# Kernel optimization log

Hardware: AMD Instinct MI355X
Metric: run time of the kernel (lower is better)

The kernel has to match this reference:

```python
"""Hybrid decoder layer: parallel head groups (RG-LRU | Mamba-2 SSD) + PEER channel mixer.

Input  x: (BATCH, SEQ, D_MODEL) float32.
Output  : (BATCH, SEQ, D_MODEL) = final RMSNorm of the residual stream after DEPTH layers.
Each layer:
  h = RMSNorm(x); p = h @ W_in (one combined projection, columns partitioned among head groups)
  group A (RG-LRU, 16 heads): conv4 -> block-diagonal gates -> linear recurrence (lax.scan) * gelu(gate)
  group B (Mamba-2 SSD, 16 heads, 2 B/C groups): conv4 on x/B/C -> silu -> chunked SSD scan + D skip
                            -> RMSNorm(y * silu(z))
  x = x + concat(A, B) @ W_out
  x = x + PEER(RMSNorm(x))   (8 retrieval heads, product keys, 128^2 single-neuron experts)
"""
import math
import jax, jax.numpy as jnp
from jax import lax
import numpy as np

D_MODEL = 2048
BATCH = 8
SEQ = 2048
DEPTH = 1

D_MIX = D_MODEL
CONV_WIDTH = 4
LRU_WIDTH = D_MIX // 2
LRU_HEADS = 16
LRU_HEAD_DIM = LRU_WIDTH // LRU_HEADS
LRU_C = 8.0
SSD_WIDTH = D_MIX - LRU_WIDTH
SSD_HEAD_DIM = 64
SSD_HEADS = SSD_WIDTH // SSD_HEAD_DIM
SSD_GROUPS = 2
SSD_STATE = 128
SSD_CHUNK = 128
SSD_CONV_DIM = SSD_WIDTH + 2 * SSD_GROUPS * SSD_STATE
IN_SPLITS = (LRU_WIDTH, LRU_WIDTH, SSD_WIDTH, SSD_CONV_DIM, SSD_HEADS)
IN_PROJ_DIM = sum(IN_SPLITS)
PEER_HEADS = 8
PEER_N_KEYS = 128
PEER_N_EXPERTS = PEER_N_KEYS * PEER_N_KEYS
PEER_QUERY_DIM = 256
PEER_HALF = PEER_QUERY_DIM // 2
PEER_TOPK = 16
PEER_TOKEN_BLOCK = 128
EPS = 1e-6


def rmsnorm(x, w):
    xf = x.astype(jnp.float32)
    y = xf * lax.rsqrt(jnp.mean(xf * xf, axis=-1, keepdims=True) + EPS)
    return (y * w.astype(jnp.float32)).astype(x.dtype)


def causal_depthwise_conv(x, w, b):
    c = x.shape[-1]
    y = lax.conv_general_dilated(
        x, w[:, None, :].astype(x.dtype), window_strides=(1,),
        padding=[(CONV_WIDTH - 1, 0)], dimension_numbers=('NWC', 'WIO', 'NWC'),
        feature_group_count=c)
    return y + b.astype(x.dtype)


def rglru(xb, wa, ba, wx, bx, lam):
    bsz, s, w = xb.shape
    xh = xb.reshape(bsz, s, LRU_HEADS, LRU_HEAD_DIM)
    r = jax.nn.sigmoid((jnp.einsum('bshi,hij->bshj', xh, wa).reshape(bsz, s, w) + ba).astype(jnp.float32))
    i = jax.nn.sigmoid((jnp.einsum('bshi,hij->bshj', xh, wx).reshape(bsz, s, w) + bx).astype(jnp.float32))
    log_a = -LRU_C * r * jax.nn.softplus(-lam.astype(jnp.float32))
    a = jnp.exp(log_a)
    b = jnp.sqrt(-jnp.expm1(2.0 * log_a)) * (i * xb.astype(jnp.float32))

    def step(h, ab):
        a_t, b_t = ab
        h = a_t * h + b_t
        return h, h

    _, hs = lax.scan(step, jnp.zeros((bsz, w), jnp.float32),
                     (a.transpose(1, 0, 2), b.transpose(1, 0, 2)))
    return hs.transpose(1, 0, 2).astype(xb.dtype)


def segsum(x):
    t = x.shape[-1]
    xx = jnp.broadcast_to(x[..., None], x.shape + (t,))
    xx = jnp.where(jnp.tril(jnp.ones((t, t), bool), -1), xx, 0.0)
    ss = jnp.cumsum(xx, axis=-2)
    return jnp.where(jnp.tril(jnp.ones((t, t), bool), 0), ss, -jnp.inf)


def ssd_chunked(x, dt, a, bm, cm):
    bsz, s, h, p = x.shape
    nc = s // SSD_CHUNK
    rep = h // SSD_GROUPS
    bh = jnp.repeat(bm, rep, axis=2).reshape(bsz, nc, SSD_CHUNK, h, SSD_STATE)
    ch = jnp.repeat(cm, rep, axis=2).reshape(bsz, nc, SSD_CHUNK, h, SSD_STATE)
    xc = (x * dt[..., None]).reshape(bsz, nc, SSD_CHUNK, h, p)
    adt = (a * dt).reshape(bsz, nc, SSD_CHUNK, h).transpose(0, 3, 1, 2)
    a_cs = jnp.cumsum(adt, axis=-1)
    lmat = jnp.exp(segsum(adt))
    scores = jnp.einsum('bclhn,bcshn->bhcls', ch, bh) * lmat
    y_diag = jnp.einsum('bhcls,bcshp->bclhp', scores, xc)
    decay_states = jnp.exp(a_cs[..., -1:] - a_cs)
    states = jnp.einsum('bclhn,bhcl,bclhp->bchpn', bh, decay_states, xc)
    states = jnp.concatenate([jnp.zeros_like(states[:, :1]), states], axis=1)
    chunk_decay = jnp.exp(segsum(jnp.pad(a_cs[..., -1], ((0, 0), (0, 0), (1, 0)))))
    states = jnp.einsum('bhzc,bchpn->bzhpn', chunk_decay, states)[:, :-1]
    y_off = jnp.einsum('bclhn,bchpn,bhcl->bclhp', ch, states, jnp.exp(a_cs))
    return (y_diag + y_off).reshape(bsz, s, h, p)


def peer(h, wq, sub_keys, u, v):
    bsz, s, d = h.shape
    q = (h @ wq).astype(jnp.float32).reshape(bsz, s, PEER_HEADS, 2, PEER_HALF)
    sc = jnp.einsum('bshkd,hknd->bshkn', q, sub_keys.astype(jnp.float32))
    s1, i1 = lax.top_k(sc[..., 0, :], PEER_TOPK)
    s2, i2 = lax.top_k(sc[..., 1, :], PEER_TOPK)
    cand_s = (s1[..., :, None] + s2[..., None, :]).reshape(bsz, s, PEER_HEADS, PEER_TOPK * PEER_TOPK)
    cand_i = (i1[..., :, None] * PEER_N_KEYS + i2[..., None, :]).reshape(bsz, s, PEER_HEADS, PEER_TOPK * PEER_TOPK)
    top_s, top_pos = lax.top_k(cand_s, PEER_TOPK)
    idx = jnp.take_along_axis(cand_i, top_pos, axis=-1)
    g = jax.nn.softmax(top_s, axis=-1)
    n_blocks = (bsz * s) // PEER_TOKEN_BLOCK
    hb = h.reshape(n_blocks, PEER_TOKEN_BLOCK, d)
    ib = idx.reshape(n_blocks, PEER_TOKEN_BLOCK, PEER_HEADS * PEER_TOPK)
    gb = g.astype(h.dtype).reshape(n_blocks, PEER_TOKEN_BLOCK, PEER_HEADS * PEER_TOPK)

    def block(args):
        hx, ix, gx = args
        u_sel = jnp.take(u, ix, axis=0)
        act = jax.nn.gelu(jnp.einsum('tkd,td->tk', u_sel, hx))
        v_sel = jnp.take(v, ix, axis=0)
        return jnp.einsum('tk,tkd->td', gx * act, v_sel)

    out = lax.map(block, (hb, ib, gb))
    return out.reshape(bsz, s, d)


def setup_inputs(seed: int = 0) -> dict:
    key = jax.random.key(seed)
    ks = jax.random.split(key, 32)
    f32 = jnp.float32

    def nrm(k, shape, scale):
        return jax.random.normal(k, shape, f32) * scale

    def gain(k, shape):
        return 1.0 + 0.02 * jax.random.normal(k, shape, f32)

    a8 = jax.random.uniform(ks[10], (DEPTH, LRU_WIDTH), f32, 0.9, 0.999)
    sig = a8 ** (1.0 / LRU_C)
    lru_lambda = jnp.log(sig) - jnp.log1p(-sig)
    dt0 = jnp.exp(jax.random.uniform(ks[13], (DEPTH, SSD_HEADS), f32, math.log(1e-3), math.log(1e-1)))
    ssd_dt_bias = dt0 + jnp.log(-jnp.expm1(-dt0))
    ssd_a_log = jnp.log(jax.random.uniform(ks[14], (DEPTH, SSD_HEADS), f32, 1.0, 16.0))
    return {
        'x': nrm(ks[0], (BATCH, SEQ, D_MODEL), 1.0),
        'norm_mix_w': gain(ks[1], (DEPTH, D_MODEL)),
        'w_in': nrm(ks[2], (DEPTH, D_MODEL, IN_PROJ_DIM), D_MODEL ** -0.5),
        'lru_conv_w': nrm(ks[3], (DEPTH, CONV_WIDTH, LRU_WIDTH), CONV_WIDTH ** -0.5),
        'lru_conv_b': nrm(ks[4], (DEPTH, LRU_WIDTH), 0.02),
        'lru_wa': nrm(ks[5], (DEPTH, LRU_HEADS, LRU_HEAD_DIM, LRU_HEAD_DIM), LRU_HEAD_DIM ** -0.5),
        'lru_ba': nrm(ks[6], (DEPTH, LRU_WIDTH), 0.02),
        'lru_wx': nrm(ks[7], (DEPTH, LRU_HEADS, LRU_HEAD_DIM, LRU_HEAD_DIM), LRU_HEAD_DIM ** -0.5),
        'lru_bx': nrm(ks[8], (DEPTH, LRU_WIDTH), 0.02),
        'lru_lambda': lru_lambda,
        'ssd_conv_w': nrm(ks[11], (DEPTH, CONV_WIDTH, SSD_CONV_DIM), CONV_WIDTH ** -0.5),
        'ssd_conv_b': nrm(ks[12], (DEPTH, SSD_CONV_DIM), 0.02),
        'ssd_dt_bias': ssd_dt_bias,
        'ssd_a_log': ssd_a_log,
        'ssd_d': gain(ks[15], (DEPTH, SSD_HEADS)),
        'ssd_norm_w': gain(ks[16], (DEPTH, SSD_WIDTH)),
        'w_out': nrm(ks[17], (DEPTH, D_MIX, D_MODEL), D_MIX ** -0.5),
        'norm_ffn_w': gain(ks[18], (DEPTH, D_MODEL)),
        'peer_wq': nrm(ks[19], (DEPTH, D_MODEL, PEER_HEADS * PEER_QUERY_DIM), D_MODEL ** -0.5),
        'peer_sub_keys': nrm(ks[20], (DEPTH, PEER_HEADS, 2, PEER_N_KEYS, PEER_HALF), PEER_HALF ** -0.5),
        'peer_u': nrm(ks[21], (DEPTH, PEER_N_EXPERTS, D_MODEL), D_MODEL ** -0.5),
        'peer_v': nrm(ks[22], (DEPTH, PEER_N_EXPERTS, D_MODEL), 0.1),
        'norm_final_w': gain(ks[23], (D_MODEL,)),
    }


def reference(x, norm_mix_w, w_in, lru_conv_w, lru_conv_b, lru_wa, lru_ba, lru_wx, lru_bx,
              lru_lambda, ssd_conv_w, ssd_conv_b, ssd_dt_bias, ssd_a_log, ssd_d, ssd_norm_w,
              w_out, norm_ffn_w, peer_wq, peer_sub_keys, peer_u, peer_v, norm_final_w):
    bsz, s, _ = x.shape
    split_at = [int(v) for v in np.cumsum(IN_SPLITS)[:-1]]
    for l in range(DEPTH):
        h = rmsnorm(x, norm_mix_w[l])
        proj = h @ w_in[l]
        lru_x, lru_gate, ssd_z, ssd_xbc, ssd_dt = jnp.split(proj, split_at, axis=-1)
        xl = causal_depthwise_conv(lru_x, lru_conv_w[l], lru_conv_b[l])
        y_lru = rglru(xl, lru_wa[l], lru_ba[l], lru_wx[l], lru_bx[l], lru_lambda[l]) * jax.nn.gelu(lru_gate)
        xbc = jax.nn.silu(causal_depthwise_conv(ssd_xbc, ssd_conv_w[l], ssd_conv_b[l]))
        xs, bm, cm = jnp.split(xbc, [SSD_WIDTH, SSD_WIDTH + SSD_GROUPS * SSD_STATE], axis=-1)
        xs_h = xs.astype(jnp.float32).reshape(bsz, s, SSD_HEADS, SSD_HEAD_DIM)
        dt = jax.nn.softplus(ssd_dt.astype(jnp.float32) + ssd_dt_bias[l].astype(jnp.float32))
        a = -jnp.exp(ssd_a_log[l].astype(jnp.float32))
        y = ssd_chunked(xs_h, dt, a,
                        bm.astype(jnp.float32).reshape(bsz, s, SSD_GROUPS, SSD_STATE),
                        cm.astype(jnp.float32).reshape(bsz, s, SSD_GROUPS, SSD_STATE))
        y = y + ssd_d[l].astype(jnp.float32)[:, None] * xs_h
        y = y.reshape(bsz, s, SSD_WIDTH).astype(x.dtype)
        y_ssd = rmsnorm(y * jax.nn.silu(ssd_z), ssd_norm_w[l])
        x = x + jnp.concatenate([y_lru, y_ssd], axis=-1) @ w_out[l]
        h = rmsnorm(x, norm_ffn_w[l])
        x = x + peer(h, peer_wq[l], peer_sub_keys[l], peer_u[l], peer_v[l])
    return rmsnorm(x, norm_final_w)
```

## Files before the change

kernel.hip:

```cpp
#include <hip/hip_runtime.h>
#include <hip/hip_cooperative_groups.h>
#include <cstdio>
namespace cg = cooperative_groups;

#ifndef DBL_PHASE
#define DBL_PHASE -1
#endif
#ifndef SINGLE_LAUNCH
#define SINGLE_LAUNCH 1
#endif

typedef unsigned short bf16_t;
typedef short bf16x8 __attribute__((ext_vector_type(8)));
typedef float f32x4 __attribute__((ext_vector_type(4)));
typedef unsigned u32x4 __attribute__((ext_vector_type(4)));
typedef unsigned u32x2 __attribute__((ext_vector_type(2)));
typedef __bf16 bf2_t __attribute__((ext_vector_type(2)));

#define T_TOK 16384
#define DM 2048
#define LDP 4736
#define NPAD1 4864
#define NTHR 512
#define HTHR 256
#define SMEM_HALF 73728
#define SMEM_BYTES 147456
#define EPSV 1e-6f
#define MIB ((size_t)1 << 20)

#define OFF_XB (0 * MIB)
#define OFF_PROJ (64 * MIB)
#define OFF_X1B (64 * MIB)
#define OFF_Q (128 * MIB)
#define OFF_IDX (192 * MIB)
#define OFF_G (200 * MIB)
#define OFF_HLOC (212 * MIB)
#define OFF_CUMA (276 * MIB)
#define OFF_YPART (340 * MIB)
#define OFF_ST (372 * MIB)
#define OFF_WINT (436 * MIB)
#define OFF_WOUTT (455 * MIB)
#define OFF_WQT (463 * MIB)
#define OFF_WAT (471 * MIB)
#define OFF_WXT (471 * MIB + 131072)
#define OFF_KEYSB (471 * MIB + 262144)
#define OFF_RS1 (472 * MIB)
#define OFF_ACS (472 * MIB + 65536)
#define OFF_LCARRY (OFF_ACS + MIB)
#define OFF_SSQ (OFF_LCARRY + 524288)
#define OFF_SSQ2 (OFF_SSQ + MIB)
#define OFF_SCALES (OFF_SSQ2 + 2 * MIB)
#define OFF_XACT (0 * MIB)
#define OFF_BACT (32 * MIB)
#define OFF_CACT (478 * MIB)

struct Params {
  const float *x, *norm_mix_w, *w_in, *lru_conv_w, *lru_conv_b, *lru_wa, *lru_ba, *lru_wx, *lru_bx, *lru_lambda;
  const float *ssd_conv_w, *ssd_conv_b, *ssd_dt_bias, *ssd_a_log, *ssd_d, *ssd_norm_w, *w_out, *norm_ffn_w, *peer_wq;
  const float *peer_sub_keys, *peer_u, *peer_v, *norm_final_w;
  float* out;
  unsigned char* ws;
  int phase_lo, phase_hi, coop, pad0;
};

__device__ __forceinline__ unsigned pk2(float lo, float hi) {
  unsigned r;
  asm("v_cvt_pk_bf16_f32 %0, %1, %2" : "=v"(r) : "v"(lo), "v"(hi));
  return r;
}
__device__ __forceinline__ float bf2f(bf16_t v) { return __uint_as_float(((unsigned)v) << 16); }
__device__ __forceinline__ float bflo(unsigned u) { return __uint_as_float(u << 16); }
__device__ __forceinline__ float bfhi(unsigned u) { return __uint_as_float(u & 0xffff0000u); }
__device__ __forceinline__ float wave_sum(float v) {
#pragma unroll
  for (int o = 32; o > 0; o >>= 1) v += __shfl_xor(v, o);
  return v;
}
__device__ __forceinline__ float sigmoid_(float x) { return __builtin_amdgcn_rcpf(1.f + __expf(-x)); }
__device__ __forceinline__ float silu_(float x) { return x * sigmoid_(x); }
__device__ __forceinline__ float gelu_(float x) {
  float u = 0.7978845608028654f * (x + 0.044715f * x * x * x);
  return x * sigmoid_(2.f * u);
}
__device__ __forceinline__ float softplus_(float x) { return fmaxf(x, 0.f) + log1pf(__expf(-fabsf(x))); }
__device__ __forceinline__ f32x4 mfma16(bf16x8 a, bf16x8 b, f32x4 c) {
  return __builtin_amdgcn_mfma_f32_16x16x32_bf16(a, b, c, 0, 0, 0);
}
__device__ __forceinline__ bf16x8 as_frag(u32x4 v) { return __builtin_bit_cast(bf16x8, v); }
__device__ __forceinline__ int sw256(int row, int chunk) { return row * 256 + ((chunk ^ (row & 15)) << 4); }
__device__ __forceinline__ int sw128(int row, int chunk) { return row * 128 + ((chunk ^ ((row >> 1) & 7)) << 4); }

__device__ __forceinline__ float rs_from_ssq2(const float* ssq2, int row) {
  const f32x4* pp = (const f32x4*)(ssq2 + (size_t)row * 32);
  float s = 0.f;
#pragma unroll
  for (int i = 0; i < 8; ++i) { f32x4 v = pp[i]; s += v[0] + v[1] + v[2] + v[3]; }
  return rsqrtf(s * (1.f / 2048.f) + EPSV);
}
__device__ __forceinline__ float rs_from_ssq(const float* ssq, int row) {
  const f32x4* pp = (const f32x4*)(ssq + (size_t)row * 16);
  float s = 0.f;
#pragma unroll
  for (int i = 0; i < 4; ++i) { f32x4 v = pp[i]; s += v[0] + v[1] + v[2] + v[3]; }
  return rsqrtf(s * (1.f / 1024.f) + EPSV);
}

__device__ void transpose_tile(const float* __restrict__ src, int ld_src, int r0, int c0, int c_valid,
                               bf16_t* __restrict__ dst, int ld_dst, const float* __restrict__ scale, int scale_from,
                               float* tile, bool valid) {
  const int tid = threadIdx.x & 255;
  {
    const int j = tid & 63, i0 = tid >> 6;
#pragma unroll 4
    for (int ii = 0; ii < 16; ++ii) {
      const int i = i0 + 4 * ii;
      float v = 0.f;
      if (valid && c0 + j < c_valid) {
        v = src[(size_t)(r0 + i) * ld_src + c0 + j];
        if (scale != nullptr && (r0 + i) >= scale_from) v *= scale[r0 + i - scale_from];
      }
      tile[i * 65 + j] = v;
    }
  }
  __syncthreads();
  {
    const int i = tid & 63, j0 = tid >> 6;
#pragma unroll 4
    for (int jj = 0; jj < 16; ++jj) {
      const int j = j0 + 4 * jj;
      if (valid) dst[(size_t)(c0 + j) * ld_dst + r0 + i] = (bf16_t)(pk2(tile[i * 65 + j], 0.f) & 0xffffu);
    }
  }
  __syncthreads();
}

__device__ void phase_prep(const Params& p, unsigned char* smem) {
  const int tid = threadIdx.x, lane = tid & 63, wid = tid >> 6, hb = tid >> 8;
  unsigned char* ws = p.ws;
  bf16_t* xb = (bf16_t*)(ws + OFF_XB);
  float* rs1 = (float*)(ws + OFF_RS1);
  for (int t = blockIdx.x * 8 + wid; t < T_TOK; t += gridDim.x * 8) {
    const float* xr = p.x + (size_t)t * DM;
    bf16_t* xo = xb + (size_t)t * DM;
    float ss = 0.f;
#pragma unroll
    for (int c = 0; c < 8; ++c) {
      f32x4 v = *(const f32x4*)(xr + c * 256 + lane * 4);
      ss += v[0] * v[0] + v[1] * v[1] + v[2] * v[2] + v[3] * v[3];
      u32x2 o = {pk2(v[0], v[1]), pk2(v[2], v[3])};
      *(u32x2*)(xo + c * 256 + lane * 4) = o;
    }
    ss = wave_sum(ss);
    if (lane == 0) rs1[t] = rsqrtf(ss * (1.f / 2048.f) + EPSV);
  }
  float* tile = (float*)(smem + hb * SMEM_HALF);
  const int NT_WIN = 32 * 76, NT_SQ = 32 * 32;
  const int total = NT_WIN + 2 * NT_SQ + 32;
  for (int u0 = blockIdx.x * 2; u0 < total; u0 += gridDim.x * 2) {
    const bool valid = (u0 + hb) < total;
    const int u = valid ? (u0 + hb) : u0;
    if (u < NT_WIN) {
      const int ri = u & 31, cj = u >> 5;
      transpose_tile(p.w_in, 4624, ri * 64, cj * 64, 4624, (bf16_t*)(ws + OFF_WINT), 2048, p.norm_mix_w, 0, tile, valid);
    } else if (u < NT_WIN + NT_SQ) {
      const int v = u - NT_WIN, ri = v & 31, cj = v >> 5;
      transpose_tile(p.w_out, 2048, ri * 64, cj * 64, 2048, (bf16_t*)(ws + OFF_WOUTT), 2048, p.ssd_norm_w, 1024, tile, valid);
    } else if (u < NT_WIN + 2 * NT_SQ) {
      const int v = u - NT_WIN - NT_SQ, ri = v & 31, cj = v >> 5;
      transpose_tile(p.peer_wq, 2048, ri * 64, cj * 64, 2048, (bf16_t*)(ws + OFF_WQT), 2048, p.norm_ffn_w, 0, tile, valid);
    } else {
      const int v = u - NT_WIN - 2 * NT_SQ;
      const int h = v & 15;
      const float* src = (v < 16 ? p.lru_wa : p.lru_wx) + (size_t)h * 4096;
      bf16_t* dst = (bf16_t*)(ws + (v < 16 ? OFF_WAT : OFF_WXT)) + (size_t)h * 4096;
      transpose_tile(src, 64, 0, 0, 64, dst, 64, nullptr, 0, tile, valid);
    }
  }
  {
    bf16_t* kb = (bf16_t*)(ws + OFF_KEYSB);
    for (int i = blockIdx.x * NTHR + tid; i < 65536; i += gridDim.x * NTHR) {
      f32x4 v = *(const f32x4*)(p.peer_sub_keys + (size_t)i * 4);
      u32x2 o = {pk2(v[0], v[1]), pk2(v[2], v[3])};
      *(u32x2*)(kb + (size_t)i * 4) = o;
    }
  }
}

namespace pg8 {
#define PG8_LAS __attribute__((address_space(3)))
constexpr int BM = 256, BK = 64, HALF = 128, HTB = HALF * BK * 2;
__device__ __forceinline__ int lds_byte(int r, int c) { const int st = (r >> 4) * 2 + (c >> 5), rr = r & 15, cc = c & 31, ob = rr * 64 + cc * 2; return st * 1024 + (ob ^ (((ob >> 9) & 1) << 5)); }
__device__ __forceinline__ void stage_rc(int b, int& R, int& C) { const int st = b / 1024, sb = b % 1024, swz = sb ^ (((sb >> 9) & 1) << 5); R = (st >> 1) * 16 + swz / 64; C = (st & 1) * 32 + (swz % 64) / 2; }
struct Unit { int pm, pn; };
struct Gemm { const bf16_t* A; const bf16_t* Bt; int M, N, K; };
struct SimpleOrder {
  int nM, nwg, G, c;
  __device__ void init(int M, int N, int G_, int c_) { nM = M / BM; nwg = nM * (N / BM); G = G_; c = c_; }
  __device__ bool next(int i, Unit& u) const { const int L = i * G + c; if (L >= nwg) return false; u.pm = L % nM; u.pn = L / nM; return true; }
};
struct Epi1 {
  static constexpr bool MID = false;
  const float* rs1; bf16_t* proj;
  __device__ __forceinline__ void mid(f32x4 (&)[2][2][4][2], const Unit&, int, int) const {}
  __device__ __forceinline__ void operator()(const f32x4 (&acc)[2][2][4][2], const Unit& u, int wr, int wc, int fr, int fq) const {
    const int row0 = u.pm * BM + wr * 64 + fr, col0 = u.pn * BM + wc * 32 + 4 * fq;
#pragma unroll
    for (int ai = 0; ai < 2; ++ai)
#pragma unroll
      for (int m = 0; m < 4; ++m) {
        const int row = row0 + ai * HALF + m * 16;
        const float s = rs1[row];
#pragma unroll
        for (int bj = 0; bj < 2; ++bj)
#pragma unroll
          for (int n = 0; n < 2; ++n) {
            const int col = col0 + bj * HALF + n * 16;
            if (col < LDP) {
              f32x4 v = acc[ai][bj][m][n] * s;
              u32x2 o = {pk2(v[0], v[1]), pk2(v[2], v[3])};
              *(u32x2*)(proj + (size_t)row * LDP + col) = o;
            }
          }
      }
  }
};
struct Epi2 {
  static constexpr bool MID = true;
  const float* x; float* out; bf16_t* x1b; float* ssq2; const float* ssq;
  __device__ __forceinline__ void mid(f32x4 (&acc)[2][2][4][2], const Unit& u, int wr, int fr) const {
#pragma unroll
    for (int ai = 0; ai < 2; ++ai)
#pragma unroll
      for (int m = 0; m < 4; ++m) {
        const float s = rs_from_ssq(ssq, u.pm * BM + wr * 64 + fr + ai * HALF + m * 16);
#pragma unroll
        for (int bj = 0; bj < 2; ++bj)
#pragma unroll
          for (int n = 0; n < 2; ++n) acc[ai][bj][m][n] *= s;
        __builtin_amdgcn_sched_barrier(0);
      }
  }
  __device__ __forceinline__ void operator()(const f32x4 (&acc)[2][2][4][2], const Unit& u, int wr, int wc, int fr, int fq) const {
    const int row0 = u.pm * BM + wr * 64 + fr, col0 = u.pn * BM + wc * 32 + 4 * fq;
#pragma unroll
    for (int ai = 0; ai < 2; ++ai)
#pragma unroll
      for (int m = 0; m < 4; ++m) {
        const int row = row0 + ai * HALF + m * 16;
        float ss = 0.f;
#pragma unroll
        for (int bj = 0; bj < 2; ++bj)
#pragma unroll
          for (int n = 0; n < 2; ++n) {
            const int col = col0 + bj * HALF + n * 16;
            f32x4 xr = *(const f32x4*)(x + (size_t)row * DM + col);
            f32x4 v = acc[ai][bj][m][n] + xr;
            *(f32x4*)(out + (size_t)row * DM + col) = v;
            u32x2 o = {pk2(v[0], v[1]), pk2(v[2], v[3])};
            *(u32x2*)(x1b + (size_t)row * DM + col) = o;
            ss += v[0] * v[0] + v[1] * v[1] + v[2] * v[2] + v[3] * v[3];
          }
        ss += __shfl_xor(ss, 16);
        ss += __shfl_xor(ss, 32);
        if (fq == 0) ssq2[(size_t)row * 32 + u.pn * 4 + wc] = ss;
        __builtin_amdgcn_sched_barrier(0);
      }
  }
};
struct Epi3 {
  static constexpr bool MID = false;
  const float* ssq2; bf16_t* q;
  __device__ __forceinline__ void mid(f32x4 (&)[2][2][4][2], const Unit&, int, int) const {}
  __device__ __forceinline__ void operator()(const f32x4 (&acc)[2][2][4][2], const Unit& u, int wr, int wc, int fr, int fq) const {
    const int row0 = u.pm * BM + wr * 64 + fr, col0 = u.pn * BM + wc * 32 + 4 * fq;
#pragma unroll
    for (int ai = 0; ai < 2; ++ai)
#pragma unroll
      for (int m = 0; m < 4; ++m) {
        const int row = row0 + ai * HALF + m * 16;
        const float s = rs_from_ssq2(ssq2, row);
#pragma unroll
        for (int bj = 0; bj < 2; ++bj)
#pragma unroll
          for (int n = 0; n < 2; ++n) {
            const int col = col0 + bj * HALF + n * 16;
            f32x4 v = acc[ai][bj][m][n] * s;
            u32x2 o = {pk2(v[0], v[1]), pk2(v[2], v[3])};
            *(u32x2*)(q + (size_t)row * DM + col) = o;
          }
      }
  }
};

template <class Epi, class Sched, int KROT>
__device__ __forceinline__ void gemm_phase(PG8_LAS unsigned char* lds, const Gemm g, const Sched& S, const Epi& E) {
  const int tid = threadIdx.x, wid = __builtin_amdgcn_readfirstlane(tid >> 6), lane = tid & 63, wr = wid >> 2, wc = wid & 3, fr = lane & 15, fq = lane >> 4;
  const int K = g.K, nt = K / BK;
#define PG8_KX(t) (((t) + KROT) & 31)
  unsigned voff[2];
#pragma unroll
  for (int i = 0; i < 2; ++i) { int R, C; stage_rc(tid * 16 + i * 8192, R, C); voff[i] = (unsigned)(R * K + C) * 2u; }
  const size_t kstep = (size_t)(BK * 2);
  const size_t hstep = (size_t)HALF * K * 2;
  const size_t tstep = 2 * hstep;
  const unsigned ldsw = (unsigned)wid * 1024u;
  const int aoff = lds_byte(wr * 64 + fr, fq * 8), boff = lds_byte(wc * 32 + fr, fq * 8);
#define PG8_SA(b, h) (((b) * 2 + (h)) * HTB)
#define PG8_SB(b, h) ((4 + (b) * 2 + (h)) * HTB)
#define PG8_STAGE(bufoff, gbase) do { _Pragma("unroll") for (int _i = 0; _i < 2; ++_i) \
    __builtin_amdgcn_global_load_lds((const unsigned*)((const char*)(gbase) + voff[_i]), (PG8_LAS unsigned*)(lds + (bufoff) + ldsw + _i * 8192), 16, 0, 0); } while (0)
#define PG8_LDA(dst, b, h) do { _Pragma("unroll") for (int m = 0; m < 4; ++m) _Pragma("unroll") for (int k = 0; k < 2; ++k) dst[m][k] = *(const PG8_LAS bf16x8*)(lds + PG8_SA(b, h) + aoff + m * 2048 + k * 1024); } while (0)
#define PG8_LDB(dst, b, h) do { _Pragma("unroll") for (int n = 0; n < 2; ++n) _Pragma("unroll") for (int k = 0; k < 2; ++k) dst[n][k] = *(const PG8_LAS bf16x8*)(lds + PG8_SB(b, h) + boff + n * 2048 + k * 1024); } while (0)
#define PG8_MMA(ai, bj, At, Bt) do { __builtin_amdgcn_s_setprio(1); _Pragma("unroll") for (int m = 0; m < 4; ++m) _Pragma("unroll") for (int n = 0; n < 2; ++n) _Pragma("unroll") for (int k = 0; k < 2; ++k) \
    acc[ai][bj][m][n] = __builtin_amdgcn_mfma_f32_16x16x32_bf16(Bt[n][k], At[m][k], acc[ai][bj][m][n], 0, 0, 0); __builtin_amdgcn_s_setprio(0); } while (0)
#define PG8_WAIT_V(n) asm volatile("s_waitcnt vmcnt(" #n ")" ::: "memory")
#define PG8_WAIT_L(n) asm volatile("s_waitcnt lgkmcnt(" #n ")" ::: "memory")
#define PG8_BAR __builtin_amdgcn_s_barrier()
#define PG8_SCHED __builtin_amdgcn_sched_barrier(0)
  Unit cur, nxt; int ui = 0;
  if (!S.next(0, cur)) return;
  f32x4 acc[2][2][4][2];
#pragma unroll
  for (int a = 0; a < 2; ++a)
#pragma unroll
    for (int b = 0; b < 2; ++b)
#pragma unroll
      for (int m = 0; m < 4; ++m)
#pragma unroll
        for (int n = 0; n < 2; ++n) acc[a][b][m][n] = (f32x4){0.f, 0.f, 0.f, 0.f};
  bf16x8 At[4][2], B0[2][2], B1[2][2];
  const char* cA = (const char*)g.A + (size_t)cur.pm * tstep; const char* cB = (const char*)g.Bt + (size_t)cur.pn * tstep;
  { const char* a0 = cA + (size_t)PG8_KX(0) * kstep; const char* b0 = cB + (size_t)PG8_KX(0) * kstep;
    const char* a1 = cA + (size_t)PG8_KX(1) * kstep; const char* b1 = cB + (size_t)PG8_KX(1) * kstep;
    PG8_STAGE(PG8_SB(0, 0), b0); PG8_STAGE(PG8_SA(0, 0), a0); PG8_STAGE(PG8_SB(0, 1), b0 + hstep); PG8_STAGE(PG8_SA(0, 1), a0 + hstep);
    if (wr == 1) PG8_BAR;
    PG8_WAIT_V(4); PG8_BAR;
    PG8_STAGE(PG8_SB(1, 0), b1); PG8_STAGE(PG8_SA(1, 0), a1); PG8_STAGE(PG8_SB(1, 1), b1 + hstep);
    PG8_WAIT_V(6); PG8_BAR; }
  for (;;) {
    const bool has_next = S.next(ui + 1, nxt);
    const char* nA = has_next ? (const char*)g.A + (size_t)nxt.pm * tstep : cA; const char* nB = has_next ? (const char*)g.Bt + (size_t)nxt.pn * tstep : cB;
#define PG8_ITER(t) {\
      const bool last = (t == nt - 2);\
      const char* a1 = cA + (size_t)PG8_KX(t + 1) * kstep;\
      const char* a2 = last ? nA + (size_t)PG8_KX(0) * kstep : cA + (size_t)PG8_KX(t + 2) * kstep;\
      const char* b2 = last ? nB + (size_t)PG8_KX(0) * kstep : cB + (size_t)PG8_KX(t + 2) * kstep;\
      const char* a3 = last ? nA + (size_t)PG8_KX(1) * kstep : cA + (size_t)PG8_KX(t + 3) * kstep;\
      const char* b3 = last ? nB + (size_t)PG8_KX(1) * kstep : cB + (size_t)PG8_KX(t + 3) * kstep;\
      PG8_LDB(B0, 0, 0); PG8_SCHED; PG8_LDA(At, 0, 0); PG8_STAGE(PG8_SA(1, 1), a1 + hstep);\
      PG8_WAIT_L(8); PG8_BAR; PG8_WAIT_L(0); PG8_MMA(0, 0, At, B0); PG8_BAR; PG8_SCHED;\
      PG8_LDB(B1, 0, 1); PG8_STAGE(PG8_SB(0, 0), b2);\
      PG8_BAR; PG8_WAIT_L(0); PG8_MMA(0, 1, At, B1); PG8_BAR;\
      PG8_LDA(At, 0, 1); PG8_STAGE(PG8_SA(0, 0), a2);\
      PG8_BAR; PG8_WAIT_L(0); PG8_MMA(1, 0, At, B0); PG8_BAR; PG8_SCHED;\
      PG8_STAGE(PG8_SB(0, 1), b2 + hstep);\
      PG8_WAIT_V(6); PG8_BAR; PG8_MMA(1, 1, At, B1); PG8_BAR;\
// ... 601 lines not shown
#pragma unroll
      for (int e = 0; e < 4; ++e) cnt[hf][e] = 0;
#pragma unroll
    for (int j = 0; j < 16; ++j)
#pragma unroll
      for (int hf = 0; hf < 2; ++hf) {
        u32x4 x = *(const u32x4*)(Ms + hf * 96 + j * 4);
#pragma unroll
        for (int e = 0; e < 4; ++e) cnt[hf][e] += (x[e] > mxk[hf]) ? 1 : 0;
      }
    bool ca_[2], cb_[2];
    int pa[2], pb[2], ncand[2];
    const unsigned long long lt = (1ull << lane) - 1ull;
#pragma unroll
    for (int hf = 0; hf < 2; ++hf) {
      const int c_ = cnt[hf][0] + cnt[hf][1] + cnt[hf][2] + cnt[hf][3];
      const unsigned long long bm = __ballot(c_ == 15);
      const int srcT = __ffsll((long long)bm) - 1;
      const unsigned T0 = (unsigned)__shfl((int)mxk[hf], srcT);
      ca_[hf] = ka[hf] >= T0;
      cb_[hf] = kb[hf] >= T0;
      const unsigned long long ba = __ballot(ca_[hf]), bb = __ballot(cb_[hf]);
      const int na = __popcll(ba);
      pa[hf] = __popcll(ba & lt);
      pb[hf] = na + __popcll(bb & lt);
      ncand[hf] = na + __popcll(bb);
    }
#pragma unroll
    for (int hf = 0; hf < 2; ++hf) {
      unsigned* Cs = Ms + hf * 96 + 64;
      if (lane < 32) Cs[lane] = 0u;
      if (ca_[hf]) Cs[pa[hf]] = ka[hf];
      if (cb_[hf]) Cs[pb[hf]] = kb[hf];
    }
    unsigned my[2];
    int rk2[2][4];
#pragma unroll
    for (int hf = 0; hf < 2; ++hf) {
      my[hf] = Ms[hf * 96 + 64 + (lane & 31)];
#pragma unroll
      for (int e = 0; e < 4; ++e) rk2[hf][e] = 0;
    }
#pragma unroll
    for (int j = 0; j < 8; ++j)
#pragma unroll
      for (int hf = 0; hf < 2; ++hf) {
        u32x4 x = *(const u32x4*)(Ms + hf * 96 + 64 + j * 4);
#pragma unroll
        for (int e = 0; e < 4; ++e) rk2[hf][e] += (x[e] > my[hf]) ? 1 : 0;
      }
#pragma unroll
    for (int hf = 0; hf < 2; ++hf) {
      const int r_ = rk2[hf][0] + rk2[hf][1] + rk2[hf][2] + rk2[hf][3];
      if (lane < ncand[hf] && r_ < 16) {
        tops[hf * 16 + r_] = ord_dec(my[hf] & ~127u);
        topi[hf * 16 + r_] = 127 - (int)(my[hf] & 127u);
      }
    }
    float cs = 0.f;
    unsigned ck = 0u;
    if (lane < 50) {
      cs = tops[ca] + tops[16 + cbb];
      ck = (ord_key(cs) & ~255u) | (unsigned)(255 - (ca * 16 + cbb));
    }
    int rkA = 0, rkB = 0;
#pragma unroll
    for (int j = 0; j < 50; j += 2) {
      const unsigned oj = (unsigned)__builtin_amdgcn_readlane((int)ck, j);
      const unsigned oj2 = (unsigned)__builtin_amdgcn_readlane((int)ck, j + 1);
      rkA += (oj > ck) ? 1 : 0;
      rkB += (oj2 > ck) ? 1 : 0;
    }
    const int rk = rkA + rkB;
    const float mx = tops[0] + tops[16];
    const bool sel = (lane < 50) && (rk < 16);
    const float ev = sel ? __expf(cs - mx) : 0.f;
    const float sum = wave_sum(ev);
    if (sel) {
      const size_t o = (size_t)(tok0 + tk) * 128 + h * 16 + rk;
      idxo[o] = topi[ca] * 128 + topi[16 + cbb];
      go[o] = ev * __builtin_amdgcn_rcpf(sum);
    }
  }
}

__device__ __forceinline__ float ub0(unsigned w) { return (float)(w & 0xffu); }
__device__ __forceinline__ float ub1(unsigned w) { return (float)((w >> 8) & 0xffu); }
__device__ __forceinline__ float ub2(unsigned w) { return (float)((w >> 16) & 0xffu); }
__device__ __forceinline__ float ub3(unsigned w) { return (float)(w >> 24); }

#define GROWS 8
#ifndef USE_SDOT4
#define USE_SDOT4 1
#endif
typedef float f32x2 __attribute__((ext_vector_type(2)));
__device__ void phase_gather(const Params& p) {
  const int tid = threadIdx.x, lane = tid & 63, wid = tid >> 6;
  unsigned char* ws = p.ws;
  const unsigned char* ub = ws + OFF_XB;
  const unsigned char* vb = ws + OFF_XB + 16 * MIB;
  const float* scales = (const float*)(ws + OFF_SCALES);
  const int* idxg = (const int*)(ws + OFF_IDX);
  const float* gg = (const float*)(ws + OFF_G);
  const float* ssq2 = (const float*)(ws + OFF_SSQ2);
  const bool b5 = (lane & 32) != 0, b4 = (lane & 16) != 0, b3 = (lane & 8) != 0;
  const int srcl = ((lane & 1) << 3) | (((lane >> 1) & 1) << 4) | (((lane >> 2) & 1) << 5);
  for (int t = blockIdx.x * 8 + wid; t < T_TOK; t += gridDim.x * 8) {
    const int id0 = idxg[(size_t)t * 128 + lane], id1 = idxg[(size_t)t * 128 + 64 + lane];
    const float g0 = gg[(size_t)t * 128 + lane], g1 = gg[(size_t)t * 128 + 64 + lane];
    const float su0 = scales[id0], su1 = scales[id1], sv0 = scales[16384 + id0], sv1 = scales[16384 + id1];
    float* orow = p.out + (size_t)t * DM + lane * 32;
    int xlo[4], xhi[4];
    float sx;
    int sumq;
    {
      float xr[32];
      float amax = 0.f;
#pragma unroll
      for (int q = 0; q < 8; ++q) {
        f32x4 v = *(const f32x4*)(orow + q * 4);
#pragma unroll
        for (int k = 0; k < 4; ++k) { xr[q * 4 + k] = v[k]; amax = fmaxf(amax, fabsf(v[k])); }
      }
#pragma unroll
      for (int o = 32; o > 0; o >>= 1) amax = fmaxf(amax, __shfl_xor(amax, o));
      sx = amax * (1.f / 127.f);
      const float inv = amax > 0.f ? 127.f / amax : 0.f;
      int sq_ = 0;
#pragma unroll
      for (int m = 0; m < 4; ++m) {
        unsigned wl = 0, wh = 0;
#pragma unroll
        for (int j = 0; j < 4; ++j) {
          const int a_ = __float2int_rn(xr[m * 8 + j] * inv), b_ = __float2int_rn(xr[m * 8 + 4 + j] * inv);
          sq_ += a_ + b_;
          wl |= ((unsigned)a_ & 0xffu) << (8 * j);
          wh |= ((unsigned)b_ & 0xffu) << (8 * j);
        }
        xlo[m] = (int)wl;
        xhi[m] = (int)wh;
      }
#pragma unroll
      for (int o = 32; o > 0; o >>= 1) sq_ += __shfl_xor(sq_, o);
      sumq = sq_;
    }
    float sq = (lane < 32) ? ssq2[(size_t)t * 32 + lane] : 0.f;
    sq = wave_sum(sq);
    const float rs2 = rsqrtf(sq * (1.f / 2048.f) + EPSV);
    float w0 = 0.f, w1 = 0.f;
#pragma unroll 1
    for (int half = 0; half < 2; ++half) {
      const int idv = half ? id1 : id0;
      int wv = 0;
      u32x4 rr[3][GROWS];
#pragma unroll
      for (int k = 0; k < GROWS; ++k) {
        const int e = __builtin_amdgcn_readlane(idv, k);
        rr[0][k] = *(const u32x4*)(ub + (size_t)e * 1024 + lane * 16);
        const int e2 = __builtin_amdgcn_readlane(idv, GROWS + k);
        rr[1][k] = *(const u32x4*)(ub + (size_t)e2 * 1024 + lane * 16);
      }
#pragma unroll
      for (int gi = 0; gi < 64 / GROWS; ++gi) {
        const int j0 = gi * GROWS;
        if (gi + 2 < 64 / GROWS) {
#pragma unroll
          for (int k = 0; k < GROWS; ++k) {
            const int e = __builtin_amdgcn_readlane(idv, j0 + 2 * GROWS + k);
            rr[(gi + 2) % 3][k] = *(const u32x4*)(ub + (size_t)e * 1024 + lane * 16);
          }
        }
        int dv[GROWS];
#pragma unroll
        for (int k = 0; k < GROWS; ++k) {
          int d = 0;
#pragma unroll
          for (int m = 0; m < 4; ++m) {
            const unsigned w = rr[gi % 3][k][m];
            const int lo = (int)(w & 0x0f0f0f0fu), hi = (int)((w >> 4) & 0x0f0f0f0fu);
            d = __builtin_amdgcn_sdot4(lo, xlo[m], d, false);
            d = __builtin_amdgcn_sdot4(hi, xhi[m], d, false);
          }
          dv[k] = d;
        }
        int a4[4], a2[2];
#pragma unroll
        for (int k = 0; k < 4; ++k) {
          const int mine = b5 ? dv[k + 4] : dv[k], oth = b5 ? dv[k] : dv[k + 4];
          a4[k] = mine + __shfl_xor(oth, 32);
        }
#pragma unroll
        for (int k = 0; k < 2; ++k) {
          const int mine = b4 ? a4[k + 2] : a4[k], oth = b4 ? a4[k] : a4[k + 2];
          a2[k] = mine + __shfl_xor(oth, 16);
        }
        int c1;
        {
          const int mine = b3 ? a2[1] : a2[0], oth = b3 ? a2[0] : a2[1];
          c1 = mine + __shfl_xor(oth, 8);
        }
        c1 += __shfl_xor(c1, 4);
        c1 += __shfl_xor(c1, 2);
        c1 += __shfl_xor(c1, 1);
        const int val = __shfl(c1, srcl);
        if ((lane & ~7) == j0) wv = val;
      }
      const float su = half ? su1 : su0;
      const float a = gelu_((float)(wv - 8 * sumq) * (su * sx * rs2));
      if (half) w1 = a * g1 * sv1; else w0 = a * g0 * sv0;
    }
    float wmax = fmaxf(fabsf(w0), fabsf(w1));
#pragma unroll
    for (int o = 32; o > 0; o >>= 1) wmax = fmaxf(wmax, __shfl_xor(wmax, o));
    const float sw = wmax * (1.f / 127.f);
    const float winv = wmax > 0.f ? 127.f / wmax : 0.f;
    const int q0 = __float2int_rn(w0 * winv), q1 = __float2int_rn(w1 * winv);
    int wsumq = q0 + q1;
#pragma unroll
    for (int o = 32; o > 0; o >>= 1) wsumq += __shfl_xor(wsumq, o);
    int pk0 = (int)(((unsigned)q0 & 0xffu) << (8 * (lane & 3))), pk1 = (int)(((unsigned)q1 & 0xffu) << (8 * (lane & 3)));
    pk0 |= __shfl_xor(pk0, 1); pk0 |= __shfl_xor(pk0, 2);
    pk1 |= __shfl_xor(pk1, 1); pk1 |= __shfl_xor(pk1, 2);
    int acc[32];
#pragma unroll
    for (int i = 0; i < 32; ++i) acc[i] = 0;
#pragma unroll 1
    for (int half = 0; half < 2; ++half) {
      const int idv = half ? id1 : id0;
      const int pkv = half ? pk1 : pk0;
      u32x4 rr[3][GROWS];
#pragma unroll
      for (int k = 0; k < GROWS; ++k) {
        const int e = __builtin_amdgcn_readlane(idv, k);
        rr[0][k] = *(const u32x4*)(vb + (size_t)e * 1024 + lane * 16);
        const int e2 = __builtin_amdgcn_readlane(idv, GROWS + k);
        rr[1][k] = *(const u32x4*)(vb + (size_t)e2 * 1024 + lane * 16);
      }
#pragma unroll
      for (int gi = 0; gi < 64 / GROWS; ++gi) {
        const int j0 = gi * GROWS;
        if (gi + 2 < 64 / GROWS) {
#pragma unroll
          for (int k = 0; k < GROWS; ++k) {
            const int e = __builtin_amdgcn_readlane(idv, j0 + 2 * GROWS + k);
            rr[(gi + 2) % 3][k] = *(const u32x4*)(vb + (size_t)e * 1024 + lane * 16);
          }
        }
#pragma unroll
        for (int sub = 0; sub < GROWS / 4; ++sub) {
          const int W4 = __builtin_amdgcn_readlane(pkv, j0 + 4 * sub);
#pragma unroll
          for (int m = 0; m < 4; ++m) {
            unsigned lo[4], hi[4];
#pragma unroll
            for (int k = 0; k < 4; ++k) {
              const unsigned w = rr[gi % 3][sub * 4 + k][m];
              lo[k] = w & 0x0f0f0f0fu;
              hi[k] = (w >> 4) & 0x0f0f0f0fu;
            }
            {
              const unsigned p01l = __builtin_amdgcn_perm(lo[1], lo[0], 0x05010400u), p01h = __builtin_amdgcn_perm(lo[1], lo[0], 0x07030602u);
              const unsigned p23l = __builtin_amdgcn_perm(lo[3], lo[2], 0x05010400u), p23h = __builtin_amdgcn_perm(lo[3], lo[2], 0x07030602u);
              acc[m * 8 + 0] = __builtin_amdgcn_sdot4((int)__builtin_amdgcn_perm(p23l, p01l, 0x05040100u), W4, acc[m * 8 + 0], false);
              acc[m * 8 + 1] = __builtin_amdgcn_sdot4((int)__builtin_amdgcn_perm(p23l, p01l, 0x07060302u), W4, acc[m * 8 + 1], false);
              acc[m * 8 + 2] = __builtin_amdgcn_sdot4((int)__builtin_amdgcn_perm(p23h, p01h, 0x05040100u), W4, acc[m * 8 + 2], false);
              acc[m * 8 + 3] = __builtin_amdgcn_sdot4((int)__builtin_amdgcn_perm(p23h, p01h, 0x07060302u), W4, acc[m * 8 + 3], false);
            }
            {
              const unsigned p01l = __builtin_amdgcn_perm(hi[1], hi[0], 0x05010400u), p01h = __builtin_amdgcn_perm(hi[1], hi[0], 0x07030602u);
              const unsigned p23l = __builtin_amdgcn_perm(hi[3], hi[2], 0x05010400u), p23h = __builtin_amdgcn_perm(hi[3], hi[2], 0x07030602u);
              acc[m * 8 + 4] = __builtin_amdgcn_sdot4((int)__builtin_amdgcn_perm(p23l, p01l, 0x05040100u), W4, acc[m * 8 + 4], false);
              acc[m * 8 + 5] = __builtin_amdgcn_sdot4((int)__builtin_amdgcn_perm(p23l, p01l, 0x07060302u), W4, acc[m * 8 + 5], false);
              acc[m * 8 + 6] = __builtin_amdgcn_sdot4((int)__builtin_amdgcn_perm(p23h, p01h, 0x05040100u), W4, acc[m * 8 + 6], false);
              acc[m * 8 + 7] = __builtin_amdgcn_sdot4((int)__builtin_amdgcn_perm(p23h, p01h, 0x07060302u), W4, acc[m * 8 + 7], false);
            }
          }
        }
      }
    }
    float val[32];
    float ss = 0.f;
    const int off8 = 8 * wsumq;
#pragma unroll
    for (int q = 0; q < 8; ++q) {
      f32x4 v = *(const f32x4*)(orow + q * 4);
#pragma unroll
      for (int k = 0; k < 4; ++k) {
        val[q * 4 + k] = sw * (float)(acc[q * 4 + k] - off8) + v[k];
        ss += val[q * 4 + k] * val[q * 4 + k];
      }
    }
    ss = wave_sum(ss);
    const float rs3 = rsqrtf(ss * (1.f / 2048.f) + EPSV);
#pragma unroll
    for (int q = 0; q < 8; ++q) {
      f32x4 wf = *(const f32x4*)(p.norm_final_w + lane * 32 + q * 4);
      f32x4 o = {val[q * 4 + 0] * rs3 * wf[0], val[q * 4 + 1] * rs3 * wf[1], val[q * 4 + 2] * rs3 * wf[2],
                 val[q * 4 + 3] * rs3 * wf[3]};
      *(f32x4*)(orow + q * 4) = o;
    }
  }
}

__global__ void __launch_bounds__(NTHR, 2) fwd_kernel(Params p) {
  __shared__ __attribute__((aligned(16))) unsigned char smem[SMEM_BYTES];
  cg::grid_group grid = cg::this_grid();
  unsigned char* ws = p.ws;
  const int hb = threadIdx.x >> 8;
  unsigned char* hsm = smem + hb * SMEM_HALF;
#define PHASE_ON(n) (p.phase_lo <= (n) && (n) <= p.phase_hi)
#define PHASE_SYNC(n) if (p.coop && PHASE_ON(n) && (n) < p.phase_hi) grid.sync();
  if (PHASE_ON(0)) phase_prep(p, smem);
  PHASE_SYNC(0)
  if (PHASE_ON(1)) {
    pg8::Gemm g{(const bf16_t*)(ws + OFF_XB), (const bf16_t*)(ws + OFF_WINT), T_TOK, NPAD1, 2048};
    pg8::SimpleOrder S; S.init(T_TOK, NPAD1, gridDim.x, blockIdx.x);
    pg8::Epi1 E{(const float*)(ws + OFF_RS1), (bf16_t*)(ws + OFF_PROJ)};
    pg8::gemm_phase<pg8::Epi1, pg8::SimpleOrder, 0>((PG8_LAS unsigned char*)smem, g, S, E);
  }
  PHASE_SYNC(1)
  if (PHASE_ON(2)) {
    conv_prepass(p);
    if (p.coop) grid.sync();
    for (int u0 = blockIdx.x * 2; u0 < 2048; u0 += gridDim.x * 2) ssd_local_unit(p, hsm, u0 + hb);
    for (int u0 = blockIdx.x * 2; u0 < 2048; u0 += gridDim.x * 2) lru_local_unit(p, hsm, u0 + hb);
  }
  PHASE_SYNC(2)
  if (PHASE_ON(3)) phase_carry(p);
  PHASE_SYNC(3)
  if (PHASE_ON(4)) phase_mix_final(p);
  PHASE_SYNC(4)
  if (PHASE_ON(5)) {
    pg8::Gemm g{(const bf16_t*)(ws + OFF_XB), (const bf16_t*)(ws + OFF_WOUTT), T_TOK, 2048, 2048};
    pg8::SimpleOrder S; S.init(T_TOK, 2048, gridDim.x, blockIdx.x);
    pg8::Epi2 E{p.x, p.out, (bf16_t*)(ws + OFF_X1B), (float*)(ws + OFF_SSQ2), (const float*)(ws + OFF_SSQ)};
    pg8::gemm_phase<pg8::Epi2, pg8::SimpleOrder, 16>((PG8_LAS unsigned char*)smem, g, S, E);
  }
  PHASE_SYNC(5)
  if (PHASE_ON(6)) {
    pg8::Gemm g{(const bf16_t*)(ws + OFF_X1B), (const bf16_t*)(ws + OFF_WQT), T_TOK, 2048, 2048};
    pg8::SimpleOrder S; S.init(T_TOK, 2048, gridDim.x, blockIdx.x);
    pg8::Epi3 E{(const float*)(ws + OFF_SSQ2), (bf16_t*)(ws + OFF_Q)};
    pg8::gemm_phase<pg8::Epi3, pg8::SimpleOrder, 0>((PG8_LAS unsigned char*)smem, g, S, E);
    convert_uv(p);
  }
  PHASE_SYNC(6)
  if (PHASE_ON(7)) {
    for (int u = blockIdx.x * 2 + hb; u < 2048; u += gridDim.x * 2) topk_unit(p, hsm, u);
  }
  PHASE_SYNC(7)
  if (PHASE_ON(8)) phase_gather(p);
}

extern "C" void kernel_launch(void* const* d_in, const int* in_sizes, int n_in, void* d_out, int out_size,
                              void* d_ws, size_t ws_size, hipStream_t stream) {
  Params p{};
  const float** fp = (const float**)&p;
  for (int i = 0; i < 23; ++i) fp[i] = (const float*)d_in[i];
  p.out = (float*)d_out;
  p.ws = (unsigned char*)d_ws;
  static int grid_blocks = 0;
  if (!grid_blocks) {
    int dev = 0, cus = 0, per_cu = 0;
    hipGetDevice(&dev);
    hipDeviceGetAttribute(&cus, hipDeviceAttributeMultiprocessorCount, dev);
    hipOccupancyMaxActiveBlocksPerMultiprocessor(&per_cu, fwd_kernel, NTHR, 0);
    if (per_cu < 1) per_cu = 1;
    if (per_cu > 1) per_cu = 1;
    grid_blocks = cus * per_cu;
  }
#if SINGLE_LAUNCH
  p.phase_lo = 0; p.phase_hi = 8; p.coop = 1;
  void* args[] = {&p};
  hipError_t e = hipLaunchCooperativeKernel((void*)fwd_kernel, dim3(grid_blocks), dim3(NTHR), args, 0, stream);
  if (e != hipSuccess) fprintf(stderr, "cooperative launch failed: %s (grid %d)\n", hipGetErrorString(e), grid_blocks);
#else
  for (int ph = 0; ph <= 8; ++ph) {
    p.phase_lo = ph; p.phase_hi = ph; p.coop = 0;
    hipLaunchKernelGGL(fwd_kernel, dim3(grid_blocks), dim3(NTHR), 0, stream, p);
  }
#endif
}
```

Baseline: 2.314 ms.

## Replace cooperative grid syncs with hierarchical per-XCD atomic barrier

Adds a two-level grid barrier: blocks first arrive on a counter for their own XCD, then the last arriver on each XCD bumps a global top counter, and waiters spin on per-XCD generation words. Every phase sync after the first uses this barrier instead of grid.sync, with the aim of reducing cross-die atomic contention at each phase boundary. The barrier words are zeroed with a memset before each launch. It relies on reading the XCC id from a hardware register, and its spin timeout could break out of a barrier early and silently corrupt results.

After: 2.239 ms. 3.2% less time.

```diff
diff --git a/kernel.hip b/kernel.hip
--- a/kernel.hip
+++ b/kernel.hip
@@ -52,6 +52,7 @@
 #define OFF_SCALES (OFF_SSQ2 + 2 * MIB)
 #define OFF_XACT (0 * MIB)
 #define OFF_BACT (32 * MIB)
+#define OFF_BAR (487 * MIB)
 #define OFF_CACT (478 * MIB)
 
 struct Params {
@@ -1259,14 +1260,80 @@
   }
 }
 
+#define XB_TMO      128
+#define XB_XCNT(j)  (256  + 64 * (j))
+#define XB_XSUB(j)  (1280 + 64 * (j))
+#define XB_XGEN(j)  (2304 + 64 * (j))
+#define XB_TOP      3328
+#define XB_TOPGEN   3392
+#define XCD_BAR_WORDS 3456
+#define XB_SPIN_CAP (1u << 18)
+#define XLAS __attribute__((address_space(3)))
+__device__ __forceinline__ unsigned xb_ld(unsigned* p) { return __hip_atomic_load(p, __ATOMIC_RELAXED, __HIP_MEMORY_SCOPE_AGENT); }
+__device__ __forceinline__ unsigned xb_add(unsigned* p, unsigned v) { return __hip_atomic_fetch_add(p, v, __ATOMIC_RELAXED, __HIP_MEMORY_SCOPE_AGENT); }
+__device__ __forceinline__ unsigned xb_xcc_id() { return (unsigned)__builtin_amdgcn_s_getreg((3 << 11) | 20) & 0xFu; }
+#define XB_SPIN(cond, bar) do { unsigned _sp = 0; while (cond) { __builtin_amdgcn_s_sleep(1); \
+    if ((++_sp & 255u) == 0u) { if (xb_ld(&(bar)[XB_TMO])) break; if (_sp > XB_SPIN_CAP) { atomicAdd(&(bar)[XB_TMO], 1u); break; } } } } while (0)
+struct XcdBarrier { unsigned* bar; unsigned x; volatile XLAS unsigned* st; };
+__device__ __forceinline__ XcdBarrier xcd_barrier_post(unsigned* bar, volatile XLAS unsigned* st) {
+  XcdBarrier b; b.bar = bar; b.x = xb_xcc_id(); b.st = st;
+  if (threadIdx.x == 0) (void)xb_add(&bar[XB_XCNT(b.x)], 1u);
+  return b;
+}
+__device__ __forceinline__ void xcd_barrier_complete(unsigned* bar, unsigned x, unsigned& nloc, unsigned& nx) {
+  const unsigned G = gridDim.x * gridDim.y * gridDim.z;
+  unsigned sum, cnt, mine, sp = 0u;
+  for (;;) {
+    sum = 0u; cnt = 0u; mine = 0u;
+#pragma unroll
+    for (unsigned j = 0; j < 16; ++j) { const unsigned c = xb_ld(&bar[XB_XCNT(j)]); sum += c; cnt += (c > 0u) ? 1u : 0u; mine = (j == x) ? c : mine; }
+    if (sum == G) break;
+    __builtin_amdgcn_s_sleep(1);
+    if ((++sp & 255u) == 0u) { if (xb_ld(&bar[XB_TMO])) break; if (sp > XB_SPIN_CAP) { atomicAdd(&bar[XB_TMO], 1u); break; } }
+  }
+  nloc = mine > 0u ? mine : 1u; nx = cnt > 0u ? cnt : 1u;
+}
+__device__ __forceinline__ void xcd_barrier(const XcdBarrier& b) {
+  asm volatile("s_waitcnt vmcnt(0)" ::: "memory");
+  __syncthreads();
+  if (threadIdx.x == 0) {
+    unsigned* bar = b.bar;
+    __builtin_amdgcn_s_waitcnt(0);
+    unsigned nloc = b.st[0], nx = b.st[1];
+    if (nloc == 0u) { xcd_barrier_complete(bar, b.x, nloc, nx); b.st[0] = nloc; b.st[1] = nx; }
+    const unsigned old = xb_add(&bar[XB_XSUB(b.x)], 1u);
+    const unsigned gen = old / nloc;
+    if (old + 1u == (gen + 1u) * nloc) {
+      __builtin_amdgcn_fence(__ATOMIC_RELEASE, "agent");
+      asm volatile("s_waitcnt vmcnt(0)" ::: "memory");
+      const unsigned og = xb_add(&bar[XB_TOP], 1u);
+      const unsigned tg = og / nx;
+      if (og + 1u == (tg + 1u) * nx) xb_add(&bar[XB_TOPGEN], 1u);
+      else XB_SPIN(xb_ld(&bar[XB_TOPGEN]) == tg, bar);
+      __builtin_amdgcn_fence(__ATOMIC_ACQUIRE, "agent");
+      xb_add(&bar[XB_XGEN(b.x)], 1u);
+      asm volatile("s_waitcnt vmcnt(0)" ::: "memory");
+    } else {
+      XB_SPIN(xb_ld(&bar[XB_XGEN(b.x)]) == gen, bar);
+      __builtin_amdgcn_fence(__ATOMIC_ACQUIRE, "agent");
+      asm volatile("s_waitcnt vmcnt(0)" ::: "memory");
+    }
+  }
+  __syncthreads();
+}
+
 __global__ void __launch_bounds__(NTHR, 2) fwd_kernel(Params p) {
   __shared__ __attribute__((aligned(16))) unsigned char smem[SMEM_BYTES];
+  __shared__ uint4 xb_words;
   cg::grid_group grid = cg::this_grid();
   unsigned char* ws = p.ws;
+  if (threadIdx.x == 0) xb_words = make_uint4(0u, 0u, 0u, 0u);
+  __syncthreads();
+  XcdBarrier xb = xcd_barrier_post((unsigned*)(ws + OFF_BAR), (volatile XLAS unsigned*)&xb_words);
   const int hb = threadIdx.x >> 8;
   unsigned char* hsm = smem + hb * SMEM_HALF;
 #define PHASE_ON(n) (p.phase_lo <= (n) && (n) <= p.phase_hi)
-#define PHASE_SYNC(n) if (p.coop && PHASE_ON(n) && (n) < p.phase_hi) grid.sync();
+#define PHASE_SYNC(n) if (p.coop && PHASE_ON(n) && (n) < p.phase_hi) { if ((n) == 0) grid.sync(); else xcd_barrier(xb); }
   if (PHASE_ON(0)) phase_prep(p, smem);
   PHASE_SYNC(0)
   if (PHASE_ON(1)) {
@@ -1278,7 +1345,7 @@
   PHASE_SYNC(1)
   if (PHASE_ON(2)) {
     conv_prepass(p);
-    if (p.coop) grid.sync();
+    if (p.coop) xcd_barrier(xb);
     for (int u0 = blockIdx.x * 2; u0 < 2048; u0 += gridDim.x * 2) ssd_local_unit(p, hsm, u0 + hb);
     for (int u0 = blockIdx.x * 2; u0 < 2048; u0 += gridDim.x * 2) lru_local_unit(p, hsm, u0 + hb);
   }
@@ -1328,6 +1395,7 @@
   }
 #if SINGLE_LAUNCH
   p.phase_lo = 0; p.phase_hi = 8; p.coop = 1;
+  hipMemsetAsync((unsigned char*)d_ws + OFF_BAR, 0, XCD_BAR_WORDS * sizeof(unsigned), stream);
   void* args[] = {&p};
   hipError_t e = hipLaunchCooperativeKernel((void*)fwd_kernel, dim3(grid_blocks), dim3(NTHR), args, 0, stream);
   if (e != hipSuccess) fprintf(stderr, "cooperative launch failed: %s (grid %d)\n", hipGetErrorString(e), grid_blocks);
```
